# Optimization experiments

Measured on AMD Instinct MI355X. Metric: run time of the kernel, lower is better.

Reference implementation:

```python
import math
import jax, jax.numpy as jnp
from jax import lax

D_MODEL = 1024
BATCH = 8
SEQ = 8192
DEPTH = 2

D_FF = 2816
N_EVEN = (DEPTH + 1) // 2
N_ODD = DEPTH // 2
S5_WIDTH = D_MODEL // 2
S5_GROUP = 16
S5_GROUPS = S5_WIDTH // S5_GROUP
S5_STATE = 64
GLA_HEADS = 4
GLA_DK = D_MODEL // 4 // GLA_HEADS
GLA_DV = D_MODEL // 2 // GLA_HEADS
GLA_RANK = 16
GLA_GATE_NORM = 16.0
RET_HEADS = 8
RET_DK = D_MODEL // RET_HEADS
RET_DV = 2 * D_MODEL // RET_HEADS
ROPE_BASE = 10000.0
CHUNK = 64
EPS = 1e-6

AB_IN = S5_WIDTH + 2 * GLA_HEADS * GLA_DK + 2 * GLA_HEADS * GLA_DV + 2 * GLA_RANK
AB_OUT = S5_WIDTH + GLA_HEADS * GLA_DV
RET_IN = 2 * RET_HEADS * RET_DK + 2 * RET_HEADS * RET_DV
RET_OUT = RET_HEADS * RET_DV


def rmsnorm(x, g):
    xf = x.astype(jnp.float32)
    y = xf * lax.rsqrt(jnp.mean(xf * xf, axis=-1, keepdims=True) + EPS)
    return (y * g.astype(jnp.float32)).astype(x.dtype)


def head_rmsnorm(o, g):
    y = o * lax.rsqrt(jnp.mean(o * o, axis=-1, keepdims=True) + EPS)
    return y * g.astype(jnp.float32).reshape(o.shape[-2], o.shape[-1])


def swiglu_ffn(h, w1, w2):
    gate, up = jnp.split(h @ w1, 2, axis=-1)
    return (jax.nn.silu(gate) * up) @ w2


def to_heads(t, n_heads):
    b, l, _ = t.shape
    return t.reshape(b, l, n_heads, -1).transpose(0, 2, 1, 3)


def flip_seq(t):
    return jnp.flip(t, axis=2)


def _complex_affine_combine(e1, e2):
    a1r, a1i, b1r, b1i = e1
    a2r, a2i, b2r, b2i = e2
    return (a2r * a1r - a2i * a1i,
            a2r * a1i + a2i * a1r,
            a2r * b1r - a2i * b1i + b2r,
            a2r * b1i + a2i * b1r + b2i)


def s5_bidirectional(u, lam_re, lam_im, b_re, b_im, c_re, c_im, log_dt, d_skip):
    f32 = jnp.float32
    uf = u.astype(f32)
    seq_len = u.shape[1]
    y = uf * d_skip.astype(f32).reshape(S5_GROUPS, S5_GROUP)
    for direction in range(2):
        lr = jnp.minimum(lam_re[direction].astype(f32), -1e-4)
        li = lam_im[direction].astype(f32)
        dt = jnp.exp(log_dt[direction].astype(f32))[:, None]
        mag = jnp.exp(lr * dt)
        ar = mag * jnp.cos(li * dt)
        ai = mag * jnp.sin(li * dt)
        den = lr * lr + li * li
        cr = ((ar - 1.0) * lr + ai * li) / den
        ci = (ai * lr - (ar - 1.0) * li) / den
        br = b_re[direction].astype(f32)
        bi = b_im[direction].astype(f32)
        bbr = cr[..., None] * br - ci[..., None] * bi
        bbi = cr[..., None] * bi + ci[..., None] * br
        bu_r = jnp.einsum('blgp,gnp->blgn', uf, bbr)
        bu_i = jnp.einsum('blgp,gnp->blgn', uf, bbi)
        a_r = jnp.broadcast_to(ar[None, None], (1, seq_len) + ar.shape)
        a_i = jnp.broadcast_to(ai[None, None], (1, seq_len) + ai.shape)
        _, _, xr, xi = lax.associative_scan(_complex_affine_combine, (a_r, a_i, bu_r, bu_i),
                                            reverse=(direction == 1), axis=1)
        y = y + jnp.einsum('blgn,gpn->blgp', xr, c_re[direction].astype(f32)) \
              - jnp.einsum('blgn,gpn->blgp', xi, c_im[direction].astype(f32))
    return y


def gla_chunked(q, k, v, g, strict):
    b_, h_, l_, dk = q.shape
    dv = v.shape[-1]
    n = l_ // CHUNK
    q = q.reshape(b_, h_, n, CHUNK, dk)
    k = k.reshape(b_, h_, n, CHUNK, dk)
    v = v.reshape(b_, h_, n, CHUNK, dv)
    g = g.reshape(b_, h_, n, CHUNK, dk)
    cum = jnp.cumsum(g, axis=3)
    q_dec = q * jnp.exp(cum)
    k_inv = k * jnp.exp(-cum)
    mask = jnp.tril(jnp.ones((CHUNK, CHUNK), dtype=bool), k=-1 if strict else 0)
    scores = jnp.where(mask, jnp.einsum('bhnid,bhnjd->bhnij', q_dec, k_inv), 0.0)
    o_intra = jnp.einsum('bhnij,bhnjv->bhniv', scores, v)
    last = cum[:, :, :, -1:, :]
    kv = jnp.einsum('bhnjd,bhnjv->bhndv', k * jnp.exp(last - cum), v)
    chunk_decay = jnp.exp(last[:, :, :, 0, :])

    def step(state, inp):
        dec, kv_c = inp
        return dec[..., None] * state + kv_c, state

    _, s_before = lax.scan(step, jnp.zeros((b_, h_, dk, dv), jnp.float32),
                           (jnp.moveaxis(chunk_decay, 2, 0), jnp.moveaxis(kv, 2, 0)))
    s_before = jnp.moveaxis(s_before, 0, 2)
    o_inter = jnp.einsum('bhnid,bhndv->bhniv', q_dec, s_before)
    return (o_intra + o_inter).reshape(b_, h_, l_, dv)


def retention_chunkwise(q, k, v, log_gamma, strict):
    b_, h_, l_, dk = q.shape
    dv = v.shape[-1]
    n = l_ // CHUNK
    q = q.reshape(b_, h_, n, CHUNK, dk)
    k = k.reshape(b_, h_, n, CHUNK, dk)
    v = v.reshape(b_, h_, n, CHUNK, dv)
    idx_i = jnp.arange(CHUNK)
    diff_i = idx_i[:, None] - idx_i[None, :]
    mask = diff_i >= (1 if strict else 0)
    idx = idx_i.astype(jnp.float32)
    diff = jnp.maximum(diff_i, 0).astype(jnp.float32)
    decay_mat = jnp.where(mask[None], jnp.exp(diff[None] * log_gamma[:, None, None]), 0.0)
    scores = jnp.einsum('bhnid,bhnjd->bhnij', q, k) * decay_mat[None, :, None]
    o_intra = jnp.einsum('bhnij,bhnjv->bhniv', scores, v)
    zeta = jnp.exp((CHUNK - 1.0 - idx)[None, :] * log_gamma[:, None])
    xi = jnp.exp((idx + 1.0)[None, :] * log_gamma[:, None])
    kv = jnp.einsum('bhnjd,bhnjv,hj->bhndv', k, v, zeta)
    chunk_decay = jnp.exp(CHUNK * log_gamma)

    def step(state, kv_c):
        return chunk_decay[None, :, None, None] * state + kv_c, state

    _, r_before = lax.scan(step, jnp.zeros((b_, h_, dk, dv), jnp.float32), jnp.moveaxis(kv, 2, 0))
    r_before = jnp.moveaxis(r_before, 0, 2)
    o_inter = jnp.einsum('bhnid,bhndv,hi->bhniv', q, r_before, xi)
    return (o_intra + o_inter).reshape(b_, h_, l_, dv)


def rotary(t):
    dk = t.shape[-1]
    half = dk // 2
    pos = jnp.arange(t.shape[2], dtype=jnp.float32)
    inv = jnp.exp(-math.log(ROPE_BASE) * jnp.arange(half, dtype=jnp.float32) / half)
    ang = pos[:, None] * inv[None, :]
    cos, sin = jnp.cos(ang), jnp.sin(ang)
    t1, t2 = t[..., :half], t[..., half:]
    return jnp.concatenate([t1 * cos - t2 * sin, t1 * sin + t2 * cos], axis=-1)


def s5_gla_mixer(h, w_in, lam_re, lam_im, b_re, b_im, c_re, c_im, log_dt, d_skip, w_glu,
                 w_gk, b_gk, gla_norm, w_out):
    b_, l_, _ = h.shape
    hk = GLA_HEADS * GLA_DK
    hv = GLA_HEADS * GLA_DV
    proj = h @ w_in
    cuts = [S5_WIDTH, S5_WIDTH + hk, S5_WIDTH + 2 * hk, S5_WIDTH + 2 * hk + hv, S5_WIDTH + 2 * hk + 2 * hv]
    u, q, k, v, og, glo = jnp.split(proj, cuts, axis=-1)
    y = s5_bidirectional(u.reshape(b_, l_, S5_GROUPS, S5_GROUP), lam_re, lam_im, b_re, b_im,
                         c_re, c_im, log_dt, d_skip).reshape(b_, l_, S5_WIDTH)
    gy = jax.nn.gelu(y).astype(h.dtype)
    s5_out = gy * jax.nn.sigmoid(gy @ w_glu)
    glo = glo.reshape(b_, l_, 2, GLA_RANK)
    gk = jnp.einsum('blsr,srk->blsk', glo, w_gk) + b_gk
    gk = jax.nn.log_sigmoid(gk.astype(jnp.float32)) / GLA_GATE_NORM
    qh = to_heads(q, GLA_HEADS).astype(jnp.float32) * GLA_DK ** -0.5
    kh = to_heads(k, GLA_HEADS).astype(jnp.float32)
    vh = to_heads(v, GLA_HEADS).astype(jnp.float32)
    gf = to_heads(gk[:, :, 0], GLA_HEADS)
    gb = to_heads(gk[:, :, 1], GLA_HEADS)
    o_f = gla_chunked(qh, kh, vh, gf, strict=False)
    o_b = flip_seq(gla_chunked(flip_seq(qh), flip_seq(kh), flip_seq(vh), flip_seq(gb), strict=True))
    o = head_rmsnorm((o_f + o_b).transpose(0, 2, 1, 3), gla_norm).reshape(b_, l_, hv)
    gla_out = o.astype(h.dtype) * jax.nn.silu(og)
    return jnp.concatenate([s5_out, gla_out], axis=-1) @ w_out


def retention_mixer(h, w_in, ret_norm, w_out):
    b_, l_, _ = h.shape
    hk = RET_HEADS * RET_DK
    hv = RET_HEADS * RET_DV
    q, k, v, og = jnp.split(h @ w_in, [hk, 2 * hk, 2 * hk + hv], axis=-1)
    qh = rotary(to_heads(q, RET_HEADS).astype(jnp.float32))
    kh = rotary(to_heads(k, RET_HEADS).astype(jnp.float32)) * RET_DK ** -0.5
    vh = to_heads(v, RET_HEADS).astype(jnp.float32)
    lg_f = jnp.log1p(-jnp.exp2(-5.0 - jnp.arange(RET_HEADS, dtype=jnp.float32)))
    lg_b = lg_f[::-1]
    o_f = retention_chunkwise(qh, kh, vh, lg_f, strict=False)
    o_b = flip_seq(retention_chunkwise(flip_seq(qh), flip_seq(kh), flip_seq(vh), lg_b, strict=True))
    o = head_rmsnorm((o_f + o_b).transpose(0, 2, 1, 3), ret_norm).reshape(b_, l_, hv)
    return (o.astype(h.dtype) * jax.nn.silu(og)) @ w_out


def setup_inputs(seed: int = 0) -> dict:
    key = jax.random.key(seed)
    ks = jax.random.split(key, 32)
    f32 = jnp.float32

    def nrm(k, shape, scale):
        return jax.random.normal(k, shape, f32) * scale

    def gain(k, shape):
        return 1.0 + 0.02 * jax.random.normal(k, shape, f32)

    n_idx = jnp.arange(S5_STATE, dtype=f32)
    return {
        'x': nrm(ks[0], (BATCH, SEQ, D_MODEL), 1.0),
        'ffn1_norm': gain(ks[1], (DEPTH, D_MODEL)),
        'ffn1_w1': nrm(ks[2], (DEPTH, D_MODEL, 2 * D_FF), D_MODEL ** -0.5),
        'ffn1_w2': nrm(ks[3], (DEPTH, D_FF, D_MODEL), D_FF ** -0.5),
        'mix_norm': gain(ks[4], (DEPTH, D_MODEL)),
        'ffn2_norm': gain(ks[5], (DEPTH, D_MODEL)),
        'ffn2_w1': nrm(ks[6], (DEPTH, D_MODEL, 2 * D_FF), D_MODEL ** -0.5),
        'ffn2_w2': nrm(ks[7], (DEPTH, D_FF, D_MODEL), D_FF ** -0.5),
        'ab_w_in': nrm(ks[8], (N_EVEN, D_MODEL, AB_IN), D_MODEL ** -0.5),
        's5_lambda_re': -0.5 + 0.01 * jax.random.normal(ks[9], (N_EVEN, 2, S5_GROUPS, S5_STATE), f32),
        's5_lambda_im': math.pi * n_idx + 0.01 * jax.random.normal(ks[10], (N_EVEN, 2, S5_GROUPS, S5_STATE), f32),
        's5_b_re': nrm(ks[11], (N_EVEN, 2, S5_GROUPS, S5_STATE, S5_GROUP), (2 * S5_GROUP) ** -0.5),
        's5_b_im': nrm(ks[12], (N_EVEN, 2, S5_GROUPS, S5_STATE, S5_GROUP), (2 * S5_GROUP) ** -0.5),
        's5_c_re': nrm(ks[13], (N_EVEN, 2, S5_GROUPS, S5_GROUP, S5_STATE), (2 * S5_STATE) ** -0.5),
        's5_c_im': nrm(ks[14], (N_EVEN, 2, S5_GROUPS, S5_GROUP, S5_STATE), (2 * S5_STATE) ** -0.5),
        's5_log_dt': jax.random.uniform(ks[15], (N_EVEN, 2, S5_GROUPS), f32, math.log(1e-3), math.log(1e-1)),
        's5_d': nrm(ks[16], (N_EVEN, S5_WIDTH), 1.0),
        's5_w_glu': nrm(ks[17], (N_EVEN, S5_WIDTH, S5_WIDTH), S5_WIDTH ** -0.5),
        'gla_w_gk': nrm(ks[18], (N_EVEN, 2, GLA_RANK, GLA_HEADS * GLA_DK), GLA_RANK ** -0.5),
        'gla_b_gk': nrm(ks[19], (N_EVEN, 2, GLA_HEADS * GLA_DK), 0.1),
        'gla_norm': gain(ks[20], (N_EVEN, GLA_HEADS * GLA_DV)),
        'ab_w_out': nrm(ks[21], (N_EVEN, AB_OUT, D_MODEL), AB_OUT ** -0.5),
        'ret_w_in': nrm(ks[22], (N_ODD, D_MODEL, RET_IN), D_MODEL ** -0.5),
        'ret_norm': gain(ks[23], (N_ODD, RET_OUT)),
# ... rest of the reference not shown
```

## Files before the change

### kernel.hip

```cpp
#include <hip/hip_runtime.h>
#include <hip/hip_cooperative_groups.h>
#include <cstdio>
#include <cstdint>
namespace cg = cooperative_groups;

#ifndef ONE_LAUNCH
#define ONE_LAUNCH 1
#endif

#ifndef PHASE_MASK
#define PHASE_MASK 0xffffffffffull
#endif
#define EN(n) (((PHASE_MASK) >> (n)) & 1ull)
#ifndef PROBE_MASK
#define PROBE_MASK 0ull
#endif
#define LAS __attribute__((address_space(3)))
typedef unsigned short bf16_t;
typedef short bf16x8 __attribute__((ext_vector_type(8)));
typedef float f32x4 __attribute__((ext_vector_type(4)));
typedef float f32x2 __attribute__((ext_vector_type(2)));
typedef unsigned u32x2 __attribute__((ext_vector_type(2)));
typedef unsigned u32x4 __attribute__((ext_vector_type(4)));
__device__ __forceinline__ u32x4 mk4(unsigned a, unsigned b, unsigned c, unsigned d) { return (u32x4){a, b, c, d}; }
// ... 3 lines not shown
constexpr int NTHR = 512;
constexpr int LDS_BYTES = 147456;
constexpr int NPHASE = 32;

struct Params { const float* in[26]; float* out; unsigned char* ws; };
typedef const __attribute__((address_space(4))) Params* CP;

constexpr size_t MiB = 1ull << 20;
constexpr size_t OFF_W1 = 0, SZ_W1 = 11 * MiB;
constexpr size_t OFF_W2 = 44 * MiB, SZ_W2 = 5 * MiB + MiB / 2;
constexpr size_t OFF_WIN0 = 66 * MiB;
constexpr size_t OFF_WGLU = 70 * MiB + MiB / 2;
constexpr size_t OFF_WOUT0 = 71 * MiB;
constexpr size_t OFF_WIN1 = 73 * MiB;
constexpr size_t OFF_WOUT1 = 85 * MiB;
constexpr size_t OFF_ROPE = 89 * MiB;
constexpr size_t OFF_KTAB = 93 * MiB;
constexpr size_t OFF_S5P = 97 * MiB;
constexpr size_t OFF_XN = 98 * MiB;
constexpr size_t OFF_R = 226 * MiB;
constexpr size_t OFF_ACT = OFF_R;
constexpr size_t OFF_PQ = OFF_R;
constexpr size_t OFF_AS5 = OFF_R + 224 * MiB;
constexpr size_t OFF_E = OFF_R + 304 * MiB;
constexpr size_t OFF_KG = OFF_R + 352 * MiB;
constexpr size_t OFF_H = OFF_R + 432 * MiB;
constexpr size_t OFF_GST = OFF_R + 448 * MiB;
constexpr size_t OFF_GDEC = OFF_R + 704 * MiB;
constexpr size_t OFF_GY = OFF_R + 706 * MiB;
constexpr size_t OFF_PROJ1 = OFF_R;
constexpr size_t OFF_RST = OFF_R + 384 * MiB;
constexpr size_t OFF_SSQ = 998 * MiB;
constexpr int SSN = 65536 * 16;
constexpr size_t OFF_XB2 = OFF_R + 448 * MiB;
constexpr size_t OFF_BAR = 1023 * MiB;
constexpr size_t OFF_OBUF = OFF_R + 640 * MiB;

__device__ __forceinline__ int otid() { int t = threadIdx.x; asm volatile("" : "+v"(t)); return t; }
__device__ __forceinline__ int obid() { int t = blockIdx.x; asm volatile("" : "+s"(t)); return t; }
__device__ __forceinline__ bf16_t f2bf(float f) { unsigned u = __float_as_uint(f); u += 0x7FFFu + ((u >> 16) & 1u); return (bf16_t)(u >> 16); }
__device__ __forceinline__ float bf2f(unsigned b) { return __uint_as_float(b << 16); }
typedef __bf16 bf16x2_t __attribute__((ext_vector_type(2)));
typedef float f32x2_t __attribute__((ext_vector_type(2)));
__device__ __forceinline__ unsigned pack2(float lo, float hi) { const f32x2_t v = {lo, hi}; const bf16x2_t b = __builtin_convertvector(v, bf16x2_t); return __builtin_bit_cast(unsigned, b); }
__device__ __forceinline__ float bflo(unsigned w) { return __uint_as_float(w << 16); }
__device__ __forceinline__ float bfhi(unsigned w) { return __uint_as_float(w & 0xffff0000u); }
__device__ __forceinline__ float fast_sigmoid(float x) { return __builtin_amdgcn_rcpf(1.0f + __expf(-x)); }
__device__ __forceinline__ float silu_f(float x) { return x * fast_sigmoid(x); }
__device__ __forceinline__ float gelu_tanh(float x) { const float u = 0.7978845608028654f * (x + 0.044715f * x * x * x); return x * fast_sigmoid(2.0f * u); }

namespace pg8 {
constexpr int BM = 256, BK = 64, HALF = 128, HTB = HALF * BK * 2, STAGE_BYTES = 8 * HTB, NXCD = 8, WGM = 8;
__device__ __forceinline__ int lds_byte(int r, int c) { const int st = (r >> 4) * 2 + (c >> 5), rr = r & 15, cc = c & 31, ob = rr * 64 + cc * 2; return st * 1024 + (ob ^ (((ob >> 9) & 1) << 5)); }
__device__ __forceinline__ void stage_rc(int b, int& R, int& C) { const int st = b / 1024, sb = b % 1024, swz = sb ^ (((sb >> 9) & 1) << 5); R = (st >> 1) * 16 + swz / 64; C = (st & 1) * 32 + (swz % 64) / 2; }

__device__ __forceinline__ int perm32(int rho) { const int n = rho >> 4, i = rho & 15; return 8 * (i >> 2) + 4 * n + (i & 3); }
struct Unit { int pm, pn, bz; };
struct Gemm { const bf16_t* A; const bf16_t* Bt; int lda, ldb, K, nM, nN, nB; size_t strideA, strideB; };

struct Sched {
    int nM, nN, nwg, total, G, c;
    __device__ void init(int nM_, int nN_, int nB_, int G_, int c_) { nM = nM_; nN = nN_; nwg = nM * nN; total = nwg * nB_; G = G_; c = c_; }
    __device__ bool next(int i, Unit& u) const {
        const long L = (long)i * G + c; if (L >= total) return false;
        u.bz = (int)(L / nwg); int wgid = (int)(L % nwg);
        { const int q = nwg / NXCD, r = nwg % NXCD, xcd = wgid % NXCD, off = wgid / NXCD; wgid = (xcd < r ? xcd * (q + 1) : r * (q + 1) + (xcd - r) * q) + off; }
        const int nig = WGM * nN, gid = wgid / nig, fm = gid * WGM, gsz = (nM - fm) < WGM ? (nM - fm) : WGM;
// ... 89 lines not shown
        if (wr == 1) PG8_BAR;
    }
    PG8_WAIT_V(0);
    PG8_BAR;
#undef PG8_SA
#undef PG8_SB
#undef PG8_STAGE
#undef PG8_LDA
#undef PG8_LDB
#undef PG8_MMA
#undef PG8_WAIT_V
#undef PG8_WAIT_L
#undef PG8_BAR
#undef PG8_SCHED
}
}
using pg8::Unit;
typedef const f32x4 (&AccRef)[2][2][4][2];

struct EpiSwiGLU {
    static constexpr bool PERM = true, RSTD = true;
    bf16_t* O; const float* SS;
    __device__ __forceinline__ void operator()(AccRef acc, const Unit& u, int wr, int wc, int fr, int fq, const LAS float* rsl) const {
        const int row0 = u.pm * 256 + wr * 64 + fr, col0 = u.pn * 128 + wc * 32 + 8 * fq;
#pragma unroll
        for (int ai = 0; ai < 2; ++ai)
#pragma unroll
            for (int m = 0; m < 4; ++m) { bf16_t* rowp = O + (size_t)(row0 + ai * 128 + m * 16) * 2816 + col0; uint4 w; const float rs = rsl[ai * 128 + wr * 64 + m * 16 + fr];
                { const f32x4 gt = rs * acc[ai][0][m][0], up = rs * acc[ai][1][m][0]; w.x = pack2(silu_f(gt[0]) * up[0], silu_f(gt[1]) * up[1]); w.y = pack2(silu_f(gt[2]) * up[2], silu_f(gt[3]) * up[3]); }
                { const f32x4 gt = rs * acc[ai][0][m][1], up = rs * acc[ai][1][m][1]; w.z = pack2(silu_f(gt[0]) * up[0], silu_f(gt[1]) * up[1]); w.w = pack2(silu_f(gt[2]) * up[2], silu_f(gt[3]) * up[3]); }
                *(uint4*)rowp = w; }
    }
};
template <bool STATS> struct EpiResid {
    static constexpr bool PERM = true, RSTD = false;
    const float* Xin; float* X; bf16_t* XB; float* SS; float alpha;
    __device__ __forceinline__ void operator()(AccRef acc, const Unit& u, int wr, int wc, int fr, int fq, const LAS float* rsl) const {
        const int row0 = u.pm * 256 + wr * 64 + fr, col0 = u.pn * 256 + wc * 32 + 8 * fq;
#pragma unroll
        for (int ai = 0; ai < 2; ++ai)
#pragma unroll
            for (int mp = 0; mp < 2; ++mp) {
                f32x4 xo[2][2][2];
#pragma unroll
                for (int mm = 0; mm < 2; ++mm)
#pragma unroll
                    for (int bj = 0; bj < 2; ++bj) { const size_t o = (size_t)(row0 + ai * 128 + (mp * 2 + mm) * 16) * 1024 + col0 + bj * 128; xo[mm][bj][0] = *(const f32x4*)(Xin + o); xo[mm][bj][1] = *(const f32x4*)(Xin + o + 4); }
#pragma unroll
                for (int mm = 0; mm < 2; ++mm) { const int m = mp * 2 + mm; const size_t ro = (size_t)(row0 + ai * 128 + m * 16) * 1024 + col0; float sq = 0.f;
#pragma unroll
                    for (int bj = 0; bj < 2; ++bj) { const size_t o = ro + bj * 128;
                        const f32x4 y0 = xo[mm][bj][0] + alpha * acc[ai][bj][m][0], y1 = xo[mm][bj][1] + alpha * acc[ai][bj][m][1]; *(f32x4*)(X + o) = y0; *(f32x4*)(X + o + 4) = y1;
                        if (STATS) { uint4 w; w.x = pack2(y0[0], y0[1]); w.y = pack2(y0[2], y0[3]); w.z = pack2(y1[0], y1[1]); w.w = pack2(y1[2], y1[3]); *(uint4*)(XB + o) = w;
                            sq += y0[0] * y0[0] + y0[1] * y0[1] + y0[2] * y0[2] + y0[3] * y0[3] + y1[0] * y1[0] + y1[1] * y1[1] + y1[2] * y1[2] + y1[3] * y1[3]; } }
                    if (STATS) { sq += __shfl_xor(sq, 16); sq += __shfl_xor(sq, 32); if (fq == 0) SS[(size_t)(row0 + ai * 128 + m * 16) * 16 + u.pn * 4 + wc] = sq; } } }
    }
};
struct EpiBf16 {
    static constexpr bool PERM = true, RSTD = true;
    bf16_t* O; int ldc; const float* SS;
    __device__ __forceinline__ void operator()(AccRef acc, const Unit& u, int wr, int wc, int fr, int fq, const LAS float* rsl) const {
        const int row0 = u.pm * 256 + wr * 64 + fr, col0 = u.pn * 256 + wc * 32 + 8 * fq;
#pragma unroll
        for (int ai = 0; ai < 2; ++ai)
#pragma unroll
            for (int m = 0; m < 4; ++m) { bf16_t* rowp = O + (size_t)(row0 + ai * 128 + m * 16) * ldc + col0; const float rs = rsl[ai * 128 + wr * 64 + m * 16 + fr];
#pragma unroll
                for (int bj = 0; bj < 2; ++bj) { const f32x4 v0 = rs * acc[ai][bj][m][0], v1 = rs * acc[ai][bj][m][1]; uint4 w; w.x = pack2(v0[0], v0[1]); w.y = pack2(v0[2], v0[3]); w.z = pack2(v1[0], v1[1]); w.w = pack2(v1[2], v1[3]);
                    *(uint4*)(rowp + bj * 128) = w; } }
    }
};
struct EpiRetIn {
    static constexpr bool PERM = true, RSTD = true;
    bf16_t* O; int ldc; const float* SS; const float* cs; const float* sn; int rowbase;
    __device__ __forceinline__ void operator()(AccRef acc, const Unit& u, int wr, int wc, int fr, int fq, const LAS float* rsl) const {
        const int row0 = u.pm * 256 + wr * 64 + fr, col0 = u.pn * 256 + wc * 32 + 8 * fq, f = 16 * wc + 4 * fq;
#pragma unroll
        for (int ai = 0; ai < 2; ++ai)
#pragma unroll
            for (int m = 0; m < 4; ++m) { const int r = row0 + ai * 128 + m * 16; bf16_t* rowp = O + (size_t)r * ldc + col0; const float rs = rsl[ai * 128 + wr * 64 + m * 16 + fr];
                f32x4 c4 = (f32x4){1.f, 1.f, 1.f, 1.f}, s4 = (f32x4){0.f, 0.f, 0.f, 0.f};
                if (u.pn < 8) { const int pos = (rowbase + r) & 8191; c4 = *(const f32x4*)(cs + pos * 64 + f); s4 = *(const f32x4*)(sn + pos * 64 + f);
                    if (u.pn >= 4) { c4 *= 0.08838834764831845f; s4 *= 0.08838834764831845f; } }
#pragma unroll
                for (int bj = 0; bj < 2; ++bj) { const f32x4 t1 = rs * acc[ai][bj][m][0], t2 = rs * acc[ai][bj][m][1]; const f32x4 v0 = t1 * c4 - t2 * s4, v1 = t1 * s4 + t2 * c4;
                    uint4 w; w.x = pack2(v0[0], v0[1]); w.y = pack2(v0[2], v0[3]); w.z = pack2(v1[0], v1[1]); w.w = pack2(v1[2], v1[3]);
                    *(uint4*)(rowp + bj * 128) = w; } }
// ... 173 lines not shown
        if (s >= t) { const float* b = Ktab + ((size_t)((g * 2 + 1) * 64 + (s - t))) * 256 + p * 16 + pp; v0 += b[0]; v1 += b[1]; }
        if (s == t) { const float dv = dsk[g * 16 + p]; if (pp == p) v0 += dv; if (pp + 1 == p) v1 += dv; }
        *(unsigned*)(KG + ((size_t)(g * 1024 + row)) * 1280 + k) = pack2(v0, v1);
    }
}

template <bool FINAL>
__device__ void phase_norm(const float* __restrict__ x, const float* __restrict__ g, bf16_t* __restrict__ xb, float* __restrict__ ss_out, float* __restrict__ outf, int b0, int nb, int rbeg, int rend) {
    const int tid_ = otid(), lane = tid_ & 63, wid = tid_ >> 6; const int bq = obid() - b0;
    if (bq < 0) return;
    f32x4 gv[4];
#pragma unroll
    for (int i = 0; i < 4; ++i) gv[i] = FINAL ? *(const f32x4*)(g + (lane + 64 * i) * 4) : (f32x4){1.f, 1.f, 1.f, 1.f};
    for (int row0 = rbeg + bq * 8 + wid; row0 < rend; row0 += nb * 16) {
        const int row1 = row0 + nb * 8; const bool has1 = row1 < rend;
        const float* xr0 = x + (size_t)row0 * 1024; const float* xr1 = x + (size_t)(has1 ? row1 : row0) * 1024; f32x4 v[4], u[4]; float ss = 0.f, st = 0.f;
#pragma unroll
        for (int i = 0; i < 4; ++i) { v[i] = *(const f32x4*)(xr0 + (lane + 64 * i) * 4); u[i] = *(const f32x4*)(xr1 + (lane + 64 * i) * 4); }
#pragma unroll
        for (int i = 0; i < 4; ++i) { ss += v[i][0] * v[i][0] + v[i][1] * v[i][1] + v[i][2] * v[i][2] + v[i][3] * v[i][3]; st += u[i][0] * u[i][0] + u[i][1] * u[i][1] + u[i][2] * u[i][2] + u[i][3] * u[i][3]; }
#pragma unroll
        for (int o = 32; o > 0; o >>= 1) { ss += __shfl_xor(ss, o); st += __shfl_xor(st, o); }
#pragma unroll
        for (int rr = 0; rr < 2; ++rr) { if (rr == 1 && !has1) break; const int row = rr ? row1 : row0; const float sv = rr ? st : ss;
            if (FINAL) { const float rstd = rsqrtf(sv * (1.0f / 1024.0f) + 1e-6f);
#pragma unroll
                for (int i = 0; i < 4; ++i) *(f32x4*)(outf + (size_t)row * 1024 + (lane + 64 * i) * 4) = (rr ? u[i] : v[i]) * rstd * gv[i]; }
            else { if (lane < 16) ss_out[(size_t)row * 16 + lane] = lane == 0 ? sv : 0.f;
#pragma unroll
                for (int i = 0; i < 4; ++i) { const f32x4 y = rr ? u[i] : v[i]; uint2 w; w.x = pack2(y[0], y[1]); w.y = pack2(y[2], y[3]); *(uint2*)(xb + (size_t)row * 1024 + (lane + 64 * i) * 4) = w; } } }
    }
}

__device__ __forceinline__ f32x4 mma16(const LAS bf16_t* As, int lda, const LAS bf16_t* Bs, int ldb, int K, f32x4 acc, int lane) {
    const int r = lane & 15, q = lane >> 4;
#pragma unroll
    for (int k = 0; k < K; k += 32) { const bf16x8 a = *(const LAS bf16x8*)(As + r * lda + k + q * 8); const bf16x8 b = *(const LAS bf16x8*)(Bs + r * ldb + k + q * 8);
        acc = __builtin_amdgcn_mfma_f32_16x16x32_bf16(b, a, acc, 0, 0, 0); }
    return acc;
}


typedef short s16x4 __attribute__((ext_vector_type(4)));
__device__ __forceinline__ bf16x8 frag_tr(const LAS bf16_t* T, int ld, int lane) {
    const int g = lane >> 4, qq = (lane & 15) >> 2, p = lane & 3;
    LAS bf16_t* a = (LAS bf16_t*)T + (8 * g + qq) * ld + 4 * p;
    const s16x4 lo = __builtin_amdgcn_ds_read_tr16_b64_v4i16((LAS s16x4*)a);
    const s16x4 hi = __builtin_amdgcn_ds_read_tr16_b64_v4i16((LAS s16x4*)(a + 4 * ld));
    return (bf16x8){lo[0], lo[1], lo[2], lo[3], hi[0], hi[1], hi[2], hi[3]};
}

__device__ __forceinline__ void lds_barrier() { asm volatile("s_waitcnt lgkmcnt(0)" ::: "memory"); __builtin_amdgcn_s_barrier(); asm volatile("" ::: "memory"); }

__device__ void phase_s5_scan(CP P) {
    const float* E = (const float*)(P->ws + OFF_E); const float* AT = (const float*)(P->ws + OFF_S5P); bf16_t* AS5 = (bf16_t*)(P->ws + OFF_AS5);
    const int tid_ = otid(); if (tid_ >= 128) return;
    for (int idx = obid() * 128 + tid_; idx < 32 * 8 * 2 * 64; idx += gridDim.x * 128) {
        const int n = idx & 63, dir = (idx >> 6) & 1, b = (idx >> 7) & 7, g = idx >> 10;
        const float ar = AT[((g * 2 + dir) * 64 + n) * 2], ai = AT[((g * 2 + dir) * 64 + n) * 2 + 1];
        float xr = 0.f, xi = 0.f;
#pragma unroll 1
        for (int c0 = 0; c0 < 128; c0 += 16) { float2 ev[16];
#pragma unroll
            for (int k = 0; k < 16; ++k) { const int c = dir == 0 ? c0 + k : 127 - (c0 + k); const size_t bc = (size_t)g * 1024 + b * 128 + c; ev[k] = *(const float2*)(E + bc * 256 + dir * 128 + n * 2); }
#pragma unroll
            for (int k = 0; k < 16; ++k) { const int c = dir == 0 ? c0 + k : 127 - (c0 + k); const size_t bc = (size_t)g * 1024 + b * 128 + c;
// ... 64 lines not shown
    lds_barrier();
    { f32x4 acc[8];
#pragma unroll
        for (int nt = 0; nt < 8; ++nt) acc[nt] = (f32x4){0.f, 0.f, 0.f, 0.f};
#pragma unroll
        for (int ks = 0; ks < 2; ++ks) { const bf16x8 af = frag_tr(kA + ks * 32 * 136 + wid * 16, 136, lane);
#pragma unroll
            for (int nt = 0; nt < 8; ++nt) { const bf16x8 bfr = frag_tr(Vs + ks * 32 * 136 + nt * 16, 136, lane); acc[nt] = __builtin_amdgcn_mfma_f32_16x16x32_bf16(bfr, af, acc[nt], 0, 0, 0); } }
        const int row = wid * 16 + (lane & 15), dir = row >> 6, d = row & 63; bf16_t* out = GST + ((size_t)(((b * 4 + h) * 2 + dir) * 128 + c)) * 8192 + d * 128 + 4 * (lane >> 4);
#pragma unroll
        for (int nt = 0; nt < 8; ++nt) { uint2 w; w.x = pack2(acc[nt][0], acc[nt][1]); w.y = pack2(acc[nt][2], acc[nt][3]); *(uint2*)(out + nt * 16) = w; } }
    lds_barrier();
}

__device__ void phase_gla_b(CP P) {
    bf16_t* GST = (bf16_t*)(P->ws + OFF_GST); const float* GDEC = (const float*)(P->ws + OFF_GDEC);
    for (int idx = obid() * NTHR + otid(); idx < 64 * 1024; idx += gridDim.x * NTHR) {
        const int bhd = idx >> 10, e = (idx & 1023) * 8, d = e >> 7, dir = bhd & 1;
        f32x4 S0 = (f32x4){0.f, 0.f, 0.f, 0.f}, S1 = S0;
        bf16_t* base = GST + ((size_t)bhd * 128) * 8192 + e; const float* dbase = GDEC + ((size_t)bhd * 128) * 64 + d;
#pragma unroll 1
        for (int c0 = 0; c0 < 128; c0 += 8) { uint4 t[8]; float dc[8];
#pragma unroll
            for (int k = 0; k < 8; ++k) { const int c = dir == 0 ? c0 + k : 127 - (c0 + k); t[k] = *(const uint4*)(base + (size_t)c * 8192); dc[k] = dbase[(size_t)c * 64]; }
#pragma unroll
            for (int k = 0; k < 8; ++k) { const int c = dir == 0 ? c0 + k : 127 - (c0 + k);
                uint4 o; o.x = pack2(S0[0], S0[1]); o.y = pack2(S0[2], S0[3]); o.z = pack2(S1[0], S1[1]); o.w = pack2(S1[2], S1[3]); *(uint4*)(base + (size_t)c * 8192) = o;
                S0 = dc[k] * S0 + (f32x4){bflo(t[k].x), bfhi(t[k].x), bflo(t[k].y), bfhi(t[k].y)}; S1 = dc[k] * S1 + (f32x4){bflo(t[k].z), bfhi(t[k].z), bflo(t[k].w), bfhi(t[k].w)}; } }
    }
}

__device__ void gla_c_unit(CP P, int unit, LAS unsigned char* lds) {
    const int c = unit & 127, h = (unit >> 7) & 3, b = unit >> 9, m0 = b * 8192 + c * 64;
    const bf16_t* PQ = (const bf16_t*)(P->ws + OFF_PQ); const bf16_t* GST = (const bf16_t*)(P->ws + OFF_GST); bf16_t* MIX = (bf16_t*)(P->ws + OFF_XN);
    const int tid = otid(), lane = tid & 63, wid = tid >> 6;
    const int t = tid >> 3, d8 = (tid & 7) * 8, v16 = (tid & 7) * 16;
    const uint4 rq = *(const uint4*)(PQ + (size_t)(m0 + t) * 1792 + h * 64 + d8), rk = *(const uint4*)(PQ + (size_t)(m0 + t) * 1792 + 256 + h * 64 + d8);
    const uint4 vr0 = *(const uint4*)(PQ + (size_t)(m0 + t) * 1792 + 512 + h * 128 + v16), vr1 = *(const uint4*)(PQ + (size_t)(m0 + t) * 1792 + 512 + h * 128 + v16 + 8);
    const uint4 ogr0 = *(const uint4*)(PQ + (size_t)(m0 + t) * 1792 + 1024 + h * 128 + v16), ogr1 = *(const uint4*)(PQ + (size_t)(m0 + t) * 1792 + 1024 + h * 128 + v16 + 8);
    uint4 sr[4];
#pragma unroll
    for (int i = 0; i < 4; ++i) { const int idx = tid + i * NTHR, v8 = (idx & 15) * 8, d = (idx >> 4) & 63, dir = idx >> 10;
        sr[i] = *(const uint4*)(GST + ((size_t)(((b * 4 + h) * 2 + dir) * 128 + c)) * 8192 + d * 128 + v8); }
    gla_gates(P, PQ, m0, h, lds);
    LAS float* G = (LAS float*)(lds + 17408);
    LAS bf16_t* Ps = (LAS bf16_t*)lds;
    LAS bf16_t* qf = (LAS bf16_t*)(lds + 51200);
    LAS bf16_t* kf = qf + 64 * 72; LAS bf16_t* qb = kf + 64 * 72; LAS bf16_t* kb = qb + 64 * 72;
    LAS bf16_t* Vs = (LAS bf16_t*)(lds + 88064);
    LAS bf16_t* Ss = (LAS bf16_t*)(lds + 105472);
    { const unsigned qw[4] = {rq.x, rq.y, rq.z, rq.w}, kw[4] = {rk.x, rk.y, rk.z, rk.w};
        unsigned oqf[4], okf[4], oqb[4], okb[4]; float cf[8], cb[8];
#pragma unroll
        for (int q = 0; q < 2; ++q) { const f32x4 a = *(const LAS f32x4*)(G + t * 64 + d8 + q * 4), bb = *(const LAS f32x4*)(G + (64 + t) * 64 + d8 + q * 4);
#pragma unroll
            for (int j = 0; j < 4; ++j) { cf[q * 4 + j] = a[j]; cb[q * 4 + j] = bb[j]; } }
#pragma unroll
        for (int i = 0; i < 4; ++i) { const float cf0 = cf[2 * i], cf1 = cf[2 * i + 1], cb0 = cb[2 * i], cb1 = cb[2 * i + 1];
            const float q0 = bflo(qw[i]) * 0.125f, q1 = bfhi(qw[i]) * 0.125f, k0 = bflo(kw[i]), k1 = bfhi(kw[i]);
            oqf[i] = pack2(q0 * __expf(cf0), q1 * __expf(cf1)); okf[i] = pack2(k0 * __expf(-cf0), k1 * __expf(-cf1));
            oqb[i] = pack2(q0 * __expf(cb0), q1 * __expf(cb1)); okb[i] = pack2(k0 * __expf(-cb0), k1 * __expf(-cb1)); }
        *(LAS u32x4*)(qf + t * 72 + d8) = mk4(oqf[0], oqf[1], oqf[2], oqf[3]); *(LAS u32x4*)(kf + t * 72 + d8) = mk4(okf[0], okf[1], okf[2], okf[3]);
        *(LAS u32x4*)(qb + t * 72 + d8) = mk4(oqb[0], oqb[1], oqb[2], oqb[3]); *(LAS u32x4*)(kb + t * 72 + d8) = mk4(okb[0], okb[1], okb[2], okb[3]);
        *(LAS u32x4*)(Vs + t * 136 + v16) = mk4(vr0.x, vr0.y, vr0.z, vr0.w); *(LAS u32x4*)(Vs + t * 136 + v16 + 8) = mk4(vr1.x, vr1.y, vr1.z, vr1.w); }
#pragma unroll
    for (int i = 0; i < 4; ++i) { const int idx = tid + i * NTHR, v8 = (idx & 15) * 8, d = (idx >> 4) & 63, dir = idx >> 10;
        *(LAS u32x4*)(Ss + (dir * 64 + d) * 136 + v8) = mk4(sr[i].x, sr[i].y, sr[i].z, sr[i].w); }
// ... 271 lines not shown
        unsigned nloc = st[0], nx = st[1];
        if (nloc == 0u) { xcd_barrier_complete(bar, x, nloc, nx); st[0] = nloc; st[1] = nx; }
        const unsigned old = xb_add(&bar[XB_XSUB(x)], 1u);
        const unsigned gen = old / nloc;
        if (old + 1u == (gen + 1u) * nloc) {
            __builtin_amdgcn_fence(__ATOMIC_RELEASE, "agent");
            asm volatile("s_waitcnt vmcnt(0)" ::: "memory");
            const unsigned og = xb_add(&bar[XB_TOP], 1u);
            const unsigned tg = og / nx;
            if (og + 1u == (tg + 1u) * nx) xb_add(&bar[XB_TOPGEN], 1u);
            else XB_SPIN(xb_ld(&bar[XB_TOPGEN]) == tg, bar);
            __builtin_amdgcn_fence(__ATOMIC_ACQUIRE, "agent");
            xb_add(&bar[XB_XGEN(x)], 1u);
            asm volatile("s_waitcnt vmcnt(0)" ::: "memory");
        } else {
            XB_SPIN(xb_ld(&bar[XB_XGEN(x)]) == gen, bar);
            __builtin_amdgcn_fence(__ATOMIC_ACQUIRE, "agent");
            asm volatile("s_waitcnt vmcnt(0)" ::: "memory");
        }
    }
    __syncthreads();
}

__global__ void __launch_bounds__(NTHR, 2) mega(Params Pval, int ph0, int ph1) {
    extern __shared__ __attribute__((aligned(16))) unsigned char lds_raw[];
    LAS unsigned char* lds = (LAS unsigned char*)lds_raw;
    volatile LAS unsigned* xb_st = (volatile LAS unsigned*)(lds + LDS_BYTES - 16);
    unsigned xb_x = 0;
    if (ph1 - ph0 > 1) { if (threadIdx.x == 0) { xb_st[0] = 0u; xb_st[1] = 0u; } __syncthreads();
        xb_x = xb_xcc_id(); if (threadIdx.x == 0) (void)xb_add((unsigned*)(Pval.ws + OFF_BAR) + XB_XCNT(xb_x), 1u); }
    for (int ph = ph0; ph < ph1; ++ph) {
        CP P = (CP)__builtin_amdgcn_kernarg_segment_ptr(); asm volatile("" : "+s"(P));
        unsigned char* ws = P->ws;
        bf16_t* XN = (bf16_t*)(ws + OFF_XN); bf16_t* ACT = (bf16_t*)(ws + OFF_ACT); float* X = P->out;
        if (ph == 1 || ph == 4 || ph == 11 || ph == 14 || ph == 17 || ph == 28) continue;
        const int reps = (((unsigned long long)(PROBE_MASK) >> ph) & 1ull) ? 2 : 1;
        for (int rep = 0; rep < reps; ++rep) {
        float* SSQ = (float*)(ws + OFF_SSQ); bf16_t* XB2 = (bf16_t*)(ws + OFF_XB2);
        int ffn = -1, sub = 0;
        if (ph >= 2 && ph <= 3) { ffn = 0; sub = ph - 1; } else if (ph >= 12 && ph <= 13) { ffn = 1; sub = ph - 11; }
        else if (ph >= 15 && ph <= 16) { ffn = 2; sub = ph - 14; } else if (ph >= 29 && ph <= 30) { ffn = 3; sub = ph - 28; }
        if (ph == 0) { if (EN(0)) phase_prologue(P, lds); }
        else if (ffn >= 0) {
            const float* xin = (ffn == 0) ? P->in[0] : X;
            const float* ssin = SSQ + (size_t)(ffn == 0 ? 0 : ffn == 1 ? 2 : ffn == 2 ? 3 : 5) * SSN;
            if (sub == 1) { if (EN(2)) { if (ffn == 0) phase_kmat(P);
                pg8::Gemm g{ffn == 1 ? XB2 : XN, (const bf16_t*)(ws + OFF_W1 + (size_t)ffn * SZ_W1), 1024, 1024, 1024, 256, 22, 1, 0, 0}; EpiSwiGLU e{ACT, ssin}; pg8::gemm_phase(lds, g, e); } }
            else { if (EN(3)) { pg8::Gemm g{ACT, (const bf16_t*)(ws + OFF_W2 + (size_t)ffn * SZ_W2), 2816, 2816, 2816, 256, 4, 1, 0, 0};
                float* ssout = SSQ + (size_t)(ffn == 0 ? 1 : ffn == 1 ? 3 : 4) * SSN;
                if (ffn == 3) { EpiResid<false> e{xin, X, nullptr, nullptr, 0.5f}; pg8::gemm_phase(lds, g, e); }
                else { EpiResid<true> e{xin, X, XN, ssout, 0.5f}; pg8::gemm_phase(lds, g, e); } } }
        }
        else if (ph == 5) { if (EN(4)) { pg8::Gemm g{XN, (const bf16_t*)(ws + OFF_WIN0), 1024, 1024, 1024, 256, 9, 1, 0, 0}; EpiWin0 e{(bf16_t*)(ws + OFF_AS5), (bf16_t*)(ws + OFF_PQ), SSQ + SSN}; pg8::gemm_phase(lds, g, e); } }
        else if (ph == 6) { if (EN(5)) {
            if (EN(16)) { pg8::Gemm g{(const bf16_t*)(ws + OFF_AS5), (const bf16_t*)(ws + OFF_H), 1280, 1024, 1024, 4, 1, 32, (size_t)1024 * 1280, (size_t)256 * 1024}; EpiS5E e{(float*)(ws + OFF_E)}; pg8::gemm_phase(lds, g, e); }
            __syncthreads();
            if (EN(17)) for (int u = obid(); u < 4096; u += gridDim.x) gla_a_unit(P, u, lds);
        } }
        else if (ph == 7) { if (EN(6)) { phase_s5_scan(P); phase_gla_b(P); } }
        else if (ph == 8) { if (EN(7)) {
            if (EN(18)) { pg8::Gemm g{(const bf16_t*)(ws + OFF_AS5), (const bf16_t*)(ws + OFF_KG), 1280, 1280, 1280, 4, 4, 32, (size_t)1024 * 1280, (size_t)1024 * 1280}; EpiS5Y e{(bf16_t*)(ws + OFF_GY)}; pg8::gemm_phase(lds, g, e); }
            __syncthreads();
            if (EN(19)) for (int u = obid(); u < 4096; u += gridDim.x) gla_c_unit(P, u, lds);
        } }
        else if (ph == 9) { if (EN(8)) { pg8::Gemm g{(const bf16_t*)(ws + OFF_GY), (const bf16_t*)(ws + OFF_WGLU), 512, 512, 512, 256, 2, 1, 0, 0}; EpiGLU e{(const bf16_t*)(ws + OFF_GY), XN}; pg8::gemm_phase(lds, g, e); } }
        else if (ph == 10) { if (EN(9)) { pg8::Gemm g{XN, (const bf16_t*)(ws + OFF_WOUT0), 1024, 1024, 1024, 256, 4, 1, 0, 0}; EpiResid<true> e{X, X, XB2, SSQ + 2 * SSN, 1.0f}; pg8::gemm_phase(lds, g, e); } }
        else if (ph >= 18 && ph <= 27) {
            const int hf = (ph - 18) / 5, s = (ph - 18) % 5;
            if (s == 0) { if (EN(10)) { pg8::Gemm g{XN + (size_t)hf * 32768 * 1024, (const bf16_t*)(ws + OFF_WIN1), 1024, 1024, 1024, 128, 24, 1, 0, 0}; EpiRetIn e{(bf16_t*)(ws + OFF_PROJ1), 6144, SSQ + 4 * SSN + (size_t)hf * 32768 * 16, (const float*)(ws + OFF_ROPE), (const float*)(ws + OFF_ROPE) + 8192 * 64, hf * 32768}; pg8::gemm_phase(lds, g, e); } }
            else if (s == 1) { if (EN(11)) for (int u = obid(); u < 1024; u += gridDim.x) ret_a_unit(P, hf, u, lds); }
            else if (s == 2) { if (EN(12)) phase_ret_b(P); }
            else if (s == 3) { if (EN(13)) for (int u = obid(); u < 2048; u += gridDim.x) ret_c_unit(P, hf, u, lds); }
            else { if (EN(14)) { pg8::Gemm g{(const bf16_t*)(ws + OFF_OBUF), (const bf16_t*)(ws + OFF_WOUT1), 2048, 2048, 2048, 128, 4, 1, 0, 0};
                float* Xh = X + (size_t)hf * 32768 * 1024; EpiResid<true> e{Xh, Xh, XN + (size_t)hf * 32768 * 1024, SSQ + 5 * SSN + (size_t)hf * 32768 * 16, 1.0f}; pg8::gemm_phase(lds, g, e); } }
        }
        else if (ph == 31) { if (EN(15)) phase_norm<true>(X, P->in[25], nullptr, nullptr, X, 0, (int)gridDim.x, 0, 65536); }
        if (rep + 1 < reps) __syncthreads();
        }
        if (ph + 1 < ph1) { if (ph == 0) cg::this_grid().sync();
            else xcd_barrier((unsigned*)(P->ws + OFF_BAR), xb_x, xb_st); }
    }
}

extern "C" void kernel_launch(void* const* d_in, const int* in_sizes, int n_in, void* d_out, int out_size, void* d_ws, size_t ws_size, hipStream_t stream) {
    static int inited = 0;
    if (!inited) { (void)hipFuncSetAttribute((const void*)mega, hipFuncAttributeMaxDynamicSharedMemorySize, LDS_BYTES); inited = 1; }
    Params p{};
    for (int i = 0; i < 26; ++i) p.in[i] = (const float*)d_in[i];
    p.out = (float*)d_out; p.ws = (unsigned char*)d_ws;
    if (ws_size < OFF_R + 770 * MiB) fprintf(stderr, "kernel_launch: workspace too small (%zu)\n", ws_size);
    const int grid = 256;
#if ONE_LAUNCH
    (void)hipMemsetAsync((unsigned char*)d_ws + OFF_BAR, 0, 16384, stream);
    int ph0 = 0, ph1 = NPHASE; void* args[] = {&p, &ph0, &ph1};
    hipError_t e = hipLaunchCooperativeKernel((const void*)mega, dim3(grid), dim3(NTHR), args, LDS_BYTES, stream);
    if (e != hipSuccess) fprintf(stderr, "cooperative launch failed: %s\n", hipGetErrorString(e));
#else
    for (int ph = 0; ph < NPHASE; ++ph) hipLaunchKernelGGL(mega, dim3(grid), dim3(NTHR), LDS_BYTES, stream, p, ph, ph + 1);
#endif
}
```

Measured before the change: 7.929 ms.

## Keep residual stream in bf16 only, dropping the fp32 residual copy

The residual stream was kept as fp32 in the output buffer, alongside a bf16 copy. Now only the bf16 copy (XN) is kept. Residual epilogues read the previous residual from bf16 and write only bf16, and the mixer output moves to a separate MIX buffer so it no longer aliases XN. A new final phase reads bf16 and writes the normalized fp32 output. This roughly halves residual read/write traffic in every residual GEMM epilogue, at the cost of accumulating rounding error from storing the residual in bf16 between layers.

After: 7.593 ms. -4.2%, faster.

```diff
diff --git a/kernel.hip b/kernel.hip
--- a/kernel.hip
+++ b/kernel.hip
@@ -59,7 +59,7 @@
 constexpr size_t OFF_RST = OFF_R + 384 * MiB;
 constexpr size_t OFF_SSQ = 998 * MiB;
 constexpr int SSN = 65536 * 16;
-constexpr size_t OFF_XB2 = OFF_R + 448 * MiB;
+constexpr size_t OFF_MIX = OFF_R + 576 * MiB;
 constexpr size_t OFF_BAR = 1023 * MiB;
 constexpr size_t OFF_OBUF = OFF_R + 640 * MiB;
 
@@ -215,9 +215,9 @@
                 *(uint4*)rowp = w; }
     }
 };
-template <bool STATS> struct EpiResid {
+template <bool STATS, bool XF32> struct EpiResid {
     static constexpr bool PERM = true, RSTD = false;
-    const float* Xin; float* X; bf16_t* XB; float* SS; float alpha;
+    const float* Xin; bf16_t* XB; float* SS; float alpha;
     __device__ __forceinline__ void operator()(AccRef acc, const Unit& u, int wr, int wc, int fr, int fq, const LAS float* rsl) const {
         const int row0 = u.pm * 256 + wr * 64 + fr, col0 = u.pn * 256 + wc * 32 + 8 * fq;
 #pragma unroll
@@ -228,14 +228,16 @@
 #pragma unroll
                 for (int mm = 0; mm < 2; ++mm)
 #pragma unroll
-                    for (int bj = 0; bj < 2; ++bj) { const size_t o = (size_t)(row0 + ai * 128 + (mp * 2 + mm) * 16) * 1024 + col0 + bj * 128; xo[mm][bj][0] = *(const f32x4*)(Xin + o); xo[mm][bj][1] = *(const f32x4*)(Xin + o + 4); }
+                    for (int bj = 0; bj < 2; ++bj) { const size_t o = (size_t)(row0 + ai * 128 + (mp * 2 + mm) * 16) * 1024 + col0 + bj * 128;
+                        if (XF32) { xo[mm][bj][0] = *(const f32x4*)(Xin + o); xo[mm][bj][1] = *(const f32x4*)(Xin + o + 4); }
+                        else { const uint4 w = *(const uint4*)(XB + o); xo[mm][bj][0] = (f32x4){bflo(w.x), bfhi(w.x), bflo(w.y), bfhi(w.y)}; xo[mm][bj][1] = (f32x4){bflo(w.z), bfhi(w.z), bflo(w.w), bfhi(w.w)}; } }
 #pragma unroll
                 for (int mm = 0; mm < 2; ++mm) { const int m = mp * 2 + mm; const size_t ro = (size_t)(row0 + ai * 128 + m * 16) * 1024 + col0; float sq = 0.f;
 #pragma unroll
                     for (int bj = 0; bj < 2; ++bj) { const size_t o = ro + bj * 128;
-                        const f32x4 y0 = xo[mm][bj][0] + alpha * acc[ai][bj][m][0], y1 = xo[mm][bj][1] + alpha * acc[ai][bj][m][1]; *(f32x4*)(X + o) = y0; *(f32x4*)(X + o + 4) = y1;
-                        if (STATS) { uint4 w; w.x = pack2(y0[0], y0[1]); w.y = pack2(y0[2], y0[3]); w.z = pack2(y1[0], y1[1]); w.w = pack2(y1[2], y1[3]); *(uint4*)(XB + o) = w;
-                            sq += y0[0] * y0[0] + y0[1] * y0[1] + y0[2] * y0[2] + y0[3] * y0[3] + y1[0] * y1[0] + y1[1] * y1[1] + y1[2] * y1[2] + y1[3] * y1[3]; } }
+                        const f32x4 y0 = xo[mm][bj][0] + alpha * acc[ai][bj][m][0], y1 = xo[mm][bj][1] + alpha * acc[ai][bj][m][1];
+                        uint4 w; w.x = pack2(y0[0], y0[1]); w.y = pack2(y0[2], y0[3]); w.z = pack2(y1[0], y1[1]); w.w = pack2(y1[2], y1[3]); *(uint4*)(XB + o) = w;
+                        if (STATS) sq += y0[0] * y0[0] + y0[1] * y0[1] + y0[2] * y0[2] + y0[3] * y0[3] + y1[0] * y1[0] + y1[1] * y1[1] + y1[2] * y1[2] + y1[3] * y1[3]; }
                     if (STATS) { sq += __shfl_xor(sq, 16); sq += __shfl_xor(sq, 32); if (fq == 0) SS[(size_t)(row0 + ai * 128 + m * 16) * 16 + u.pn * 4 + wc] = sq; } } }
     }
 };
@@ -475,6 +477,31 @@
     }
 }
 
+__device__ void phase_final(const bf16_t* __restrict__ xr, const float* __restrict__ g, float* __restrict__ outf) {
+    const int tid_ = otid(), lane = tid_ & 63, wid = tid_ >> 6;
+    f32x4 gv[4];
+#pragma unroll
+    for (int i = 0; i < 4; ++i) gv[i] = *(const f32x4*)(g + lane * 16 + i * 4);
+    const int nb8 = (int)gridDim.x * 8;
+    for (int row0 = obid() * 8 + wid; row0 < 65536; row0 += nb8 * 2) { const int row1 = row0 + nb8; const bool has1 = row1 < 65536;
+        const uint4 a0 = *(const uint4*)(xr + (size_t)row0 * 1024 + lane * 16), a1 = *(const uint4*)(xr + (size_t)row0 * 1024 + lane * 16 + 8);
+        const uint4 b0 = *(const uint4*)(xr + (size_t)(has1 ? row1 : row0) * 1024 + lane * 16), b1 = *(const uint4*)(xr + (size_t)(has1 ? row1 : row0) * 1024 + lane * 16 + 8);
+        f32x4 v[4] = {(f32x4){bflo(a0.x), bfhi(a0.x), bflo(a0.y), bfhi(a0.y)}, (f32x4){bflo(a0.z), bfhi(a0.z), bflo(a0.w), bfhi(a0.w)}, (f32x4){bflo(a1.x), bfhi(a1.x), bflo(a1.y), bfhi(a1.y)}, (f32x4){bflo(a1.z), bfhi(a1.z), bflo(a1.w), bfhi(a1.w)}};
+        f32x4 w[4] = {(f32x4){bflo(b0.x), bfhi(b0.x), bflo(b0.y), bfhi(b0.y)}, (f32x4){bflo(b0.z), bfhi(b0.z), bflo(b0.w), bfhi(b0.w)}, (f32x4){bflo(b1.x), bfhi(b1.x), bflo(b1.y), bfhi(b1.y)}, (f32x4){bflo(b1.z), bfhi(b1.z), bflo(b1.w), bfhi(b1.w)}};
+        float ss = 0.f, st = 0.f;
+#pragma unroll
+        for (int i = 0; i < 4; ++i) { ss += v[i][0] * v[i][0] + v[i][1] * v[i][1] + v[i][2] * v[i][2] + v[i][3] * v[i][3]; st += w[i][0] * w[i][0] + w[i][1] * w[i][1] + w[i][2] * w[i][2] + w[i][3] * w[i][3]; }
+#pragma unroll
+        for (int o = 32; o > 0; o >>= 1) { ss += __shfl_xor(ss, o); st += __shfl_xor(st, o); }
+        const float r0 = rsqrtf(ss * (1.0f / 1024.0f) + 1e-6f), r1 = rsqrtf(st * (1.0f / 1024.0f) + 1e-6f);
+#pragma unroll
+        for (int i = 0; i < 4; ++i) *(f32x4*)(outf + (size_t)row0 * 1024 + lane * 16 + i * 4) = v[i] * r0 * gv[i];
+        if (has1) {
+#pragma unroll
+            for (int i = 0; i < 4; ++i) *(f32x4*)(outf + (size_t)row1 * 1024 + lane * 16 + i * 4) = w[i] * r1 * gv[i]; }
+    }
+}
+
 __device__ __forceinline__ f32x4 mma16(const LAS bf16_t* As, int lda, const LAS bf16_t* Bs, int ldb, int K, f32x4 acc, int lane) {
     const int r = lane & 15, q = lane >> 4;
 #pragma unroll
@@ -605,7 +632,7 @@
 
 __device__ void gla_c_unit(CP P, int unit, LAS unsigned char* lds) {
     const int c = unit & 127, h = (unit >> 7) & 3, b = unit >> 9, m0 = b * 8192 + c * 64;
-    const bf16_t* PQ = (const bf16_t*)(P->ws + OFF_PQ); const bf16_t* GST = (const bf16_t*)(P->ws + OFF_GST); bf16_t* MIX = (bf16_t*)(P->ws + OFF_XN);
+    const bf16_t* PQ = (const bf16_t*)(P->ws + OFF_PQ); const bf16_t* GST = (const bf16_t*)(P->ws + OFF_GST); bf16_t* MIX = (bf16_t*)(P->ws + OFF_MIX);
     const int tid = otid(), lane = tid & 63, wid = tid >> 6;
     const int t = tid >> 3, d8 = (tid & 7) * 8, v16 = (tid & 7) * 16;
     const uint4 rq = *(const uint4*)(PQ + (size_t)(m0 + t) * 1792 + h * 64 + d8), rk = *(const uint4*)(PQ + (size_t)(m0 + t) * 1792 + 256 + h * 64 + d8);
@@ -943,24 +970,24 @@
     for (int ph = ph0; ph < ph1; ++ph) {
         CP P = (CP)__builtin_amdgcn_kernarg_segment_ptr(); asm volatile("" : "+s"(P));
         unsigned char* ws = P->ws;
-        bf16_t* XN = (bf16_t*)(ws + OFF_XN); bf16_t* ACT = (bf16_t*)(ws + OFF_ACT); float* X = P->out;
+        bf16_t* XN = (bf16_t*)(ws + OFF_XN); bf16_t* ACT = (bf16_t*)(ws + OFF_ACT);
         if (ph == 1 || ph == 4 || ph == 11 || ph == 14 || ph == 17 || ph == 28) continue;
         const int reps = (((unsigned long long)(PROBE_MASK) >> ph) & 1ull) ? 2 : 1;
         for (int rep = 0; rep < reps; ++rep) {
-        float* SSQ = (float*)(ws + OFF_SSQ); bf16_t* XB2 = (bf16_t*)(ws + OFF_XB2);
+        float* SSQ = (float*)(ws + OFF_SSQ); bf16_t* MIXB = (bf16_t*)(ws + OFF_MIX);
         int ffn = -1, sub = 0;
         if (ph >= 2 && ph <= 3) { ffn = 0; sub = ph - 1; } else if (ph >= 12 && ph <= 13) { ffn = 1; sub = ph - 11; }
         else if (ph >= 15 && ph <= 16) { ffn = 2; sub = ph - 14; } else if (ph >= 29 && ph <= 30) { ffn = 3; sub = ph - 28; }
         if (ph == 0) { if (EN(0)) phase_prologue(P, lds); }
         else if (ffn >= 0) {
-            const float* xin = (ffn == 0) ? P->in[0] : X;
             const float* ssin = SSQ + (size_t)(ffn == 0 ? 0 : ffn == 1 ? 2 : ffn == 2 ? 3 : 5) * SSN;
             if (sub == 1) { if (EN(2)) { if (ffn == 0) phase_kmat(P);
-                pg8::Gemm g{ffn == 1 ? XB2 : XN, (const bf16_t*)(ws + OFF_W1 + (size_t)ffn * SZ_W1), 1024, 1024, 1024, 256, 22, 1, 0, 0}; EpiSwiGLU e{ACT, ssin}; pg8::gemm_phase(lds, g, e); } }
+                pg8::Gemm g{XN, (const bf16_t*)(ws + OFF_W1 + (size_t)ffn * SZ_W1), 1024, 1024, 1024, 256, 22, 1, 0, 0}; EpiSwiGLU e{ACT, ssin}; pg8::gemm_phase(lds, g, e); } }
             else { if (EN(3)) { pg8::Gemm g{ACT, (const bf16_t*)(ws + OFF_W2 + (size_t)ffn * SZ_W2), 2816, 2816, 2816, 256, 4, 1, 0, 0};
                 float* ssout = SSQ + (size_t)(ffn == 0 ? 1 : ffn == 1 ? 3 : 4) * SSN;
-                if (ffn == 3) { EpiResid<false> e{xin, X, nullptr, nullptr, 0.5f}; pg8::gemm_phase(lds, g, e); }
-                else { EpiResid<true> e{xin, X, XN, ssout, 0.5f}; pg8::gemm_phase(lds, g, e); } } }
+                if (ffn == 3) { EpiResid<false, false> e{nullptr, XN, nullptr, 0.5f}; pg8::gemm_phase(lds, g, e); }
+                else if (ffn == 0) { EpiResid<true, true> e{P->in[0], XN, ssout, 0.5f}; pg8::gemm_phase(lds, g, e); }
+                else { EpiResid<true, false> e{nullptr, XN, ssout, 0.5f}; pg8::gemm_phase(lds, g, e); } } }
         }
         else if (ph == 5) { if (EN(4)) { pg8::Gemm g{XN, (const bf16_t*)(ws + OFF_WIN0), 1024, 1024, 1024, 256, 9, 1, 0, 0}; EpiWin0 e{(bf16_t*)(ws + OFF_AS5), (bf16_t*)(ws + OFF_PQ), SSQ + SSN}; pg8::gemm_phase(lds, g, e); } }
         else if (ph == 6) { if (EN(5)) {
@@ -974,8 +1001,8 @@
             __syncthreads();
             if (EN(19)) for (int u = obid(); u < 4096; u += gridDim.x) gla_c_unit(P, u, lds);
         } }
-        else if (ph == 9) { if (EN(8)) { pg8::Gemm g{(const bf16_t*)(ws + OFF_GY), (const bf16_t*)(ws + OFF_WGLU), 512, 512, 512, 256, 2, 1, 0, 0}; EpiGLU e{(const bf16_t*)(ws + OFF_GY), XN}; pg8::gemm_phase(lds, g, e); } }
-        else if (ph == 10) { if (EN(9)) { pg8::Gemm g{XN, (const bf16_t*)(ws + OFF_WOUT0), 1024, 1024, 1024, 256, 4, 1, 0, 0}; EpiResid<true> e{X, X, XB2, SSQ + 2 * SSN, 1.0f}; pg8::gemm_phase(lds, g, e); } }
+        else if (ph == 9) { if (EN(8)) { pg8::Gemm g{(const bf16_t*)(ws + OFF_GY), (const bf16_t*)(ws + OFF_WGLU), 512, 512, 512, 256, 2, 1, 0, 0}; EpiGLU e{(const bf16_t*)(ws + OFF_GY), MIXB}; pg8::gemm_phase(lds, g, e); } }
+        else if (ph == 10) { if (EN(9)) { pg8::Gemm g{MIXB, (const bf16_t*)(ws + OFF_WOUT0), 1024, 1024, 1024, 256, 4, 1, 0, 0}; EpiResid<true, false> e{nullptr, XN, SSQ + 2 * SSN, 1.0f}; pg8::gemm_phase(lds, g, e); } }
         else if (ph >= 18 && ph <= 27) {
             const int hf = (ph - 18) / 5, s = (ph - 18) % 5;
             if (s == 0) { if (EN(10)) { pg8::Gemm g{XN + (size_t)hf * 32768 * 1024, (const bf16_t*)(ws + OFF_WIN1), 1024, 1024, 1024, 128, 24, 1, 0, 0}; EpiRetIn e{(bf16_t*)(ws + OFF_PROJ1), 6144, SSQ + 4 * SSN + (size_t)hf * 32768 * 16, (const float*)(ws + OFF_ROPE), (const float*)(ws + OFF_ROPE) + 8192 * 64, hf * 32768}; pg8::gemm_phase(lds, g, e); } }
@@ -983,9 +1010,9 @@
             else if (s == 2) { if (EN(12)) phase_ret_b(P); }
             else if (s == 3) { if (EN(13)) for (int u = obid(); u < 2048; u += gridDim.x) ret_c_unit(P, hf, u, lds); }
             else { if (EN(14)) { pg8::Gemm g{(const bf16_t*)(ws + OFF_OBUF), (const bf16_t*)(ws + OFF_WOUT1), 2048, 2048, 2048, 128, 4, 1, 0, 0};
-                float* Xh = X + (size_t)hf * 32768 * 1024; EpiResid<true> e{Xh, Xh, XN + (size_t)hf * 32768 * 1024, SSQ + 5 * SSN + (size_t)hf * 32768 * 16, 1.0f}; pg8::gemm_phase(lds, g, e); } }
+                EpiResid<true, false> e{nullptr, XN + (size_t)hf * 32768 * 1024, SSQ + 5 * SSN + (size_t)hf * 32768 * 16, 1.0f}; pg8::gemm_phase(lds, g, e); } }
         }
-        else if (ph == 31) { if (EN(15)) phase_norm<true>(X, P->in[25], nullptr, nullptr, X, 0, (int)gridDim.x, 0, 65536); }
+        else if (ph == 31) { if (EN(15)) phase_final(XN, P->in[25], P->out); }
         if (rep + 1 < reps) __syncthreads();
         }
         if (ph + 1 < ph1) { if (ph == 0) cg::this_grid().sync();
```
